# Optimization experiments

Measured on AMD Instinct MI355X. Metric: run time of the kernel, lower is better.

Reference implementation:

```python
"""Hybrid decoder layer: conditioned macaron SwiGLU FFNs around a parallel-branch token mixer.

One layer (DEPTH layers in general), all mixers causal:
  h = x + 0.5 * gate1(c) * SwiGLU_1(adaLN_1(RMSNorm(x), c))
  u = adaLN_2(RMSNorm(h), c)
  [q_sb,k_sb,v_sb | q_dn,k_dn,v_dn,z_dn,b_dn,a_dn | r_sb,r_dn] = u @ W_in   (one combined projection)
  y_sb = Up_sb(StickBreakingAttention(QKNorm(q_sb), QKNorm(k_sb), v_sb))   (8 heads x 64)
  y_dn = Up_dn(GatedDeltaNet(conv+silu(q,k,v), beta, decay, out-gate z))     (4 heads x 128)
  h = h + gate2(c) * W_out(sigmoid(r_sb) * y_sb + sigmoid(r_dn) * y_dn)
  out = h + 0.5 * gate3(c) * SwiGLU_2(adaLN_3(RMSNorm(h), c))
Inputs: x (BATCH, SEQ, D_MODEL), c (BATCH, D_MODEL), per-layer weights stacked on a leading DEPTH axis.
Output: (BATCH, SEQ, D_MODEL).
"""
import jax, jax.numpy as jnp
from jax import lax
import numpy as np

D_MODEL = 1024
BATCH = 8
SEQ = 2048
DEPTH = 1

SB_HEADS = 8
SB_HEAD_DIM = 64
SB_BLOCK = 128
DN_HEADS = 4
DN_KEY_DIM = 128
DN_VALUE_DIM = 128
DN_CONV = 4
DN_CHUNK = 64
D_FF = 2816
N_MOD = 9
EPS = 1e-6

SB_W = SB_HEADS * SB_HEAD_DIM
DN_QK_W = DN_HEADS * DN_KEY_DIM
DN_V_W = DN_HEADS * DN_VALUE_DIM
IN_SPLITS = (SB_W, SB_W, SB_W, DN_QK_W, DN_QK_W, DN_V_W, DN_V_W, DN_HEADS, DN_HEADS, D_MODEL, D_MODEL)
IN_WIDTH = 3 * SB_W + 2 * DN_QK_W + 2 * DN_V_W + 2 * DN_HEADS + 2 * D_MODEL


def rms_norm(x, gain):
    xf = x.astype(jnp.float32)
    y = xf * lax.rsqrt(jnp.mean(xf * xf, axis=-1, keepdims=True) + EPS)
    return (y * gain.astype(jnp.float32)).astype(x.dtype)


def l2_norm(x):
    xf = x.astype(jnp.float32)
    return xf * lax.rsqrt(jnp.sum(xf * xf, axis=-1, keepdims=True) + EPS)


def modulate(x, shift, scale):
    return x * (1.0 + scale) + shift


def swiglu(u, w_in, w_out):
    a, b = jnp.split(u @ w_in, 2, axis=-1)
    return (jax.nn.silu(a) * b) @ w_out


def causal_depthwise_conv(x, w):
    k = w.shape[0]
    return lax.conv_general_dilated(
        x, w[:, None, :].astype(x.dtype), window_strides=(1,), padding=[(k - 1, 0)],
        dimension_numbers=("NWC", "WIO", "NWC"), feature_group_count=x.shape[-1])


def stick_breaking_attention(q, k, v):
    seq = q.shape[2]
    scale = SB_HEAD_DIM ** -0.5
    outs = []
    for blk in range(seq // SB_BLOCK):
        start = blk * SB_BLOCK
        end = start + SB_BLOCK
        qb = q[:, :, start:end]
        kb = k[:, :, :end]
        vb = v[:, :, :end]
        z = jnp.einsum("bhqd,bhkd->bhqk", qb, kb, preferred_element_type=jnp.float32) * scale
        t_pos = start + jnp.arange(SB_BLOCK)[:, None]
        s_pos = jnp.arange(end)[None, :]
        causal = s_pos < t_pos
        log_beta = jax.nn.log_sigmoid(z)
        log_keep = jnp.where(causal, jax.nn.log_sigmoid(-z), 0.0)
        later = lax.cumsum(log_keep, axis=3, reverse=True) - log_keep
        w = jnp.where(causal, jnp.exp(log_beta + later), 0.0)
        outs.append(jnp.einsum("bhqk,bhkd->bhqd", w.astype(v.dtype), vb))
    return jnp.concatenate(outs, axis=2)


def gated_delta_rule_chunked(q, k, v, g, beta):
    bsz, seq, nh, dk = q.shape
    dv = v.shape[-1]
    c = DN_CHUNK
    n = seq // c
    f32 = jnp.float32
    q = q.astype(f32) * (dk ** -0.5)
    chunk = lambda a: a.astype(f32).transpose(0, 2, 1, 3).reshape(bsz, nh, n, c, a.shape[-1])
    q, k, v = chunk(q), chunk(k), chunk(v)
    g = jnp.cumsum(g.astype(f32).transpose(0, 2, 1).reshape(bsz, nh, n, c), axis=-1)
    beta = beta.astype(f32).transpose(0, 2, 1).reshape(bsz, nh, n, c)
    kb = k * beta[..., None]
    vb = v * beta[..., None]
    incl = jnp.tril(jnp.ones((c, c), dtype=bool))
    strict = jnp.tril(jnp.ones((c, c), dtype=bool), -1)
    diff = g[..., :, None] - g[..., None, :]
    decay = jnp.where(incl, jnp.exp(jnp.where(incl, diff, 0.0)), 0.0)
    lower = jnp.where(strict, jnp.einsum("bhnid,bhnjd->bhnij", kb, k) * decay, 0.0)
    rhs = jnp.concatenate([vb, kb * jnp.exp(g)[..., None]], axis=-1)
    sol = lax.linalg.triangular_solve(lower, rhs, left_side=True, lower=True, unit_diagonal=True)
    u, w = sol[..., :dv], sol[..., dv:]
    a_qk = jnp.where(incl, jnp.einsum("bhnid,bhnjd->bhnij", q, k) * decay, 0.0)

    def step(state, inp):
        q_c, k_c, u_c, w_c, g_c, a_c = inp
        v_new = u_c - jnp.matmul(w_c, state)
        o = jnp.matmul(q_c * jnp.exp(g_c)[..., None], state) + jnp.matmul(a_c, v_new)
        g_last = g_c[..., -1]
        k_dec = k_c * jnp.exp(g_last[..., None] - g_c)[..., None]
        state = state * jnp.exp(g_last)[..., None, None] + jnp.einsum("bhcd,bhce->bhde", k_dec, v_new)
        return state, o

    xs = tuple(jnp.moveaxis(a, 2, 0) for a in (q, k, u, w, g, a_qk))
    state0 = jnp.zeros((bsz, nh, dk, dv), f32)
    _, o = lax.scan(step, state0, xs)
    o = jnp.moveaxis(o, 0, 2).reshape(bsz, nh, seq, dv)
    return o.transpose(0, 2, 1, 3)


def hybrid_mixer(u, w_in, g_q_sb, g_k_sb, w_conv, a_log, dt_bias, g_dn_out, w_up_sb, w_up_dn, w_out):
    bsz, seq, _ = u.shape
    offsets = [int(o) for o in np.cumsum(IN_SPLITS)[:-1]]
    (q_sb, k_sb, v_sb, q_dn, k_dn, v_dn, z_dn, b_dn, a_dn, r_sb, r_dn) = jnp.split(u @ w_in, offsets, axis=-1)

    to_heads = lambda t: t.reshape(bsz, seq, SB_HEADS, SB_HEAD_DIM)
    q_a = rms_norm(to_heads(q_sb), g_q_sb).transpose(0, 2, 1, 3)
    k_a = rms_norm(to_heads(k_sb), g_k_sb).transpose(0, 2, 1, 3)
    v_a = to_heads(v_sb).transpose(0, 2, 1, 3)
    y_sb = stick_breaking_attention(q_a, k_a, v_a)
    y_sb = y_sb.transpose(0, 2, 1, 3).reshape(bsz, seq, SB_W) @ w_up_sb

    qkv = jax.nn.silu(causal_depthwise_conv(jnp.concatenate([q_dn, k_dn, v_dn], axis=-1), w_conv))
    q_b, k_b, v_b = jnp.split(qkv, [DN_QK_W, 2 * DN_QK_W], axis=-1)
    q_b = l2_norm(q_b.reshape(bsz, seq, DN_HEADS, DN_KEY_DIM))
    k_b = l2_norm(k_b.reshape(bsz, seq, DN_HEADS, DN_KEY_DIM))
    v_b = v_b.reshape(bsz, seq, DN_HEADS, DN_VALUE_DIM)
    beta = jax.nn.sigmoid(b_dn.astype(jnp.float32))
    g = -jnp.exp(a_log.astype(jnp.float32)) * jax.nn.softplus(a_dn.astype(jnp.float32) + dt_bias.astype(jnp.float32))
    o = gated_delta_rule_chunked(q_b, k_b, v_b, g, beta)
    o = rms_norm(o, g_dn_out) * jax.nn.silu(z_dn.reshape(bsz, seq, DN_HEADS, DN_VALUE_DIM).astype(jnp.float32))
    y_dn = o.reshape(bsz, seq, DN_V_W).astype(u.dtype) @ w_up_dn

    merged = jax.nn.sigmoid(r_sb) * y_sb + jax.nn.sigmoid(r_dn) * y_dn
    return merged @ w_out


def setup_inputs(seed: int = 0) -> dict:
    key = jax.random.key(seed)
    ks = jax.random.split(key, 24)
    nrm = lambda k, shape, fan_in: jax.random.normal(k, shape, jnp.float32) * (fan_in ** -0.5)
    gain = lambda k, shape: 1.0 + 0.02 * jax.random.normal(k, shape, jnp.float32)
    dt = jnp.exp(jax.random.uniform(ks[14], (DEPTH, DN_HEADS), jnp.float32, np.log(1e-3), np.log(1e-1)))
    return {
        "x": jax.random.normal(ks[0], (BATCH, SEQ, D_MODEL), jnp.float32),
        "c": jax.random.normal(ks[1], (BATCH, D_MODEL), jnp.float32),
        "w_ada": nrm(ks[2], (DEPTH, D_MODEL, N_MOD * D_MODEL), D_MODEL),
        "b_ada": 0.02 * jax.random.normal(ks[3], (DEPTH, N_MOD * D_MODEL), jnp.float32),
        "g_ffn1": gain(ks[4], (DEPTH, D_MODEL)),
        "w_ffn1_in": nrm(ks[5], (DEPTH, D_MODEL, 2 * D_FF), D_MODEL),
        "w_ffn1_out": nrm(ks[6], (DEPTH, D_FF, D_MODEL), D_FF),
        "g_mix": gain(ks[7], (DEPTH, D_MODEL)),
        "w_in": nrm(ks[8], (DEPTH, D_MODEL, IN_WIDTH), D_MODEL),
        "g_q_sb": gain(ks[9], (DEPTH, SB_HEAD_DIM)),
        "g_k_sb": gain(ks[10], (DEPTH, SB_HEAD_DIM)),
        "w_conv": nrm(ks[11], (DEPTH, DN_CONV, 2 * DN_QK_W + DN_V_W), DN_CONV),
        "a_log": jnp.log(jax.random.uniform(ks[12], (DEPTH, DN_HEADS), jnp.float32, 1.0, 16.0)),
        "dt_bias": dt + jnp.log(-jnp.expm1(-dt)),
        "g_dn_out": gain(ks[13], (DEPTH, DN_VALUE_DIM)),
        "w_up_sb": nrm(ks[15], (DEPTH, SB_W, D_MODEL), SB_W),
        "w_up_dn": nrm(ks[16], (DEPTH, DN_V_W, D_MODEL), DN_V_W),
        "w_out": nrm(ks[17], (DEPTH, D_MODEL, D_MODEL), D_MODEL),
        "g_ffn2": gain(ks[18], (DEPTH, D_MODEL)),
        "w_ffn2_in": nrm(ks[19], (DEPTH, D_MODEL, 2 * D_FF), D_MODEL),
        "w_ffn2_out": nrm(ks[20], (DEPTH, D_FF, D_MODEL), D_FF),
    }


def reference(x, c, w_ada, b_ada, g_ffn1, w_ffn1_in, w_ffn1_out, g_mix, w_in, g_q_sb, g_k_sb, w_conv,
              a_log, dt_bias, g_dn_out, w_up_sb, w_up_dn, w_out, g_ffn2, w_ffn2_in, w_ffn2_out):
    h = x
    cond = jax.nn.silu(c)
    for l in range(DEPTH):
        mod = cond @ w_ada[l] + b_ada[l]
        sh1, sc1, gt1, sh2, sc2, gt2, sh3, sc3, gt3 = [m[:, None, :] for m in jnp.split(mod, N_MOD, axis=-1)]
        u = modulate(rms_norm(h, g_ffn1[l]), sh1, sc1)
        h = h + 0.5 * gt1 * swiglu(u, w_ffn1_in[l], w_ffn1_out[l])
        u = modulate(rms_norm(h, g_mix[l]), sh2, sc2)
        h = h + gt2 * hybrid_mixer(u, w_in[l], g_q_sb[l], g_k_sb[l], w_conv[l], a_log[l], dt_bias[l],
                                   g_dn_out[l], w_up_sb[l], w_up_dn[l], w_out[l])
        u = modulate(rms_norm(h, g_ffn2[l]), sh3, sc3)
        h = h + 0.5 * gt3 * swiglu(u, w_ffn2_in[l], w_ffn2_out[l])
    return h.astype(x.dtype)
```

## Files before the change

### kernel.hip

```cpp
#include <hip/hip_runtime.h>
#include <hip/hip_cooperative_groups.h>
#include <cstdio>
namespace cg = cooperative_groups;

#define LAS __attribute__((address_space(3)))
typedef unsigned short bf16_t;
typedef short bf16x8 __attribute__((ext_vector_type(8)));
typedef float f32x4 __attribute__((ext_vector_type(4)));
typedef unsigned u32x4 __attribute__((ext_vector_type(4)));
typedef unsigned u32x2 __attribute__((ext_vector_type(2)));
typedef float f32x16 __attribute__((ext_vector_type(16)));
typedef float f32x2 __attribute__((ext_vector_type(2)));
typedef __bf16 nbf16x2 __attribute__((ext_vector_type(2)));

constexpr int T = 16384, D = 1024, SEQ = 2048, NB = 8, FF = 2816, NIN = 5632, INW = 5640, NMOD = 9216;
constexpr int C_QSB = 0, C_KSB = 512, C_VSB = 1024, C_QDN = 1536, C_KDN = 2048, C_VDN = 2560, C_ZDN = 3072, C_RSB = 3584, C_RDN = 4608;
constexpr float EPS = 1e-6f;
constexpr int LDS_BYTES = 131072 + 64;
constexpr size_t MiB = 1024 * 1024;
constexpr size_t WS_MOD = 0, WS_BG = 512 * 1024, WS_SS = 242 * MiB, WS_W = 2 * MiB;
constexpr size_t W_FFIN = WS_W, W_FFOUT = W_FFIN + (size_t)2 * FF * D * 2, W_IN = W_FFOUT + (size_t)D * FF * 2, W_UPSB = W_IN + (size_t)NIN * D * 2,
                 W_UPDN = W_UPSB + (size_t)D * 512 * 2, W_OUT = W_UPDN + (size_t)D * 512 * 2, W_END = W_OUT + (size_t)D * D * 2;
constexpr size_t WS_U = 34 * MiB, WS_P = 66 * MiB;
static_assert(W_END <= WS_U, "weights overflow");
// ... 266 lines not shown
    LAS float* sc = (LAS float*)lds; LAS float* red = (LAS float*)(lds + 32768);
    for (int i = tid; i < NB * D; i += 512) sc[i] = fsilu(p.in[I_C][i]);
    __syncthreads();
    const float* wa = p.in[I_WADA] + cb * 64 + lane;
    float acc[NB];
#pragma unroll
    for (int b = 0; b < NB; ++b) acc[b] = 0.f;
    for (int k = wave * 128; k < wave * 128 + 128; k += 16) {
        float w[16];
#pragma unroll
        for (int e = 0; e < 16; ++e) w[e] = wa[(size_t)(k + e) * NMOD];
#pragma unroll
        for (int b = 0; b < NB; ++b)
#pragma unroll
            for (int e4 = 0; e4 < 4; ++e4) { const f32x4 s = *(const LAS f32x4*)(sc + b * D + k + 4 * e4); acc[b] += s[0] * w[4 * e4] + s[1] * w[4 * e4 + 1] + s[2] * w[4 * e4 + 2] + s[3] * w[4 * e4 + 3]; }
    }
#pragma unroll
    for (int b = 0; b < NB; ++b) red[(wave * NB + b) * 64 + lane] = acc[b];
    __syncthreads();
    { const int b = tid >> 6; float s = p.in[I_BADA][cb * 64 + lane];
#pragma unroll
        for (int w = 0; w < 8; ++w) s += red[(w * NB + b) * 64 + lane];
        ((float*)(p.ws + WS_MOD))[b * NMOD + cb * 64 + lane] = s; }
    __syncthreads();
}

template <bool DN>
__device__ __forceinline__ void norm_mod_phase(const Params& p, LAS unsigned char* lds, const float* src, const float* gain, int midx, bf16_t* dst, int tid, int wave, int lane) {
    const float* mod = (const float*)(p.ws + WS_MOD);
    LAS float* wl = (LAS float*)lds;
    if (DN) { for (int i = tid; i < D * 8; i += 512) { const int k = i >> 3, j = i & 7; wl[8 * k + 4 * (k >> 2) + j] = p.in[I_WIN][(size_t)k * INW + C_RSB + j]; } __syncthreads(); }
    f32x4 g4[4];
#pragma unroll
    for (int j = 0; j < 4; ++j) g4[j] = ((const f32x4*)gain)[lane + 64 * j];
    for (int row = blockIdx.x * 8 + wave; row < T; row += gridDim.x * 8) {
        const int b = row >> 11;
        const f32x4* xr = (const f32x4*)(src + (size_t)row * D) + lane;
        const f32x4* shp = (const f32x4*)(mod + (size_t)b * NMOD + midx * D) + lane; const f32x4* scp = shp + D / 4;
        f32x4 v[4]; float ss = 0.f;
#pragma unroll
        for (int j = 0; j < 4; ++j) { v[j] = xr[64 * j]; ss += (v[j][0] * v[j][0] + v[j][1] * v[j][1]) + (v[j][2] * v[j][2] + v[j][3] * v[j][3]); }
        const float rstd = 1.0f / sqrtf(wave_sum(ss) * (1.f / D) + EPS);
        u32x2* o8 = (u32x2*)(dst + (size_t)row * D) + lane;
        float dot[8];
        if (DN) {
#pragma unroll
            for (int e = 0; e < 8; ++e) dot[e] = 0.f; }
#pragma unroll
        for (int j = 0; j < 4; ++j) { const f32x4 sh = shp[64 * j], sc = scp[64 * j];
            const f32x4 uu = v[j] * rstd * g4[j] * (sc + 1.0f) + sh;
            u32x2 w; w.x = pk2(uu[0], uu[1]); w.y = pk2(uu[2], uu[3]); o8[64 * j] = w;
            if (DN) {
#pragma unroll
                for (int e = 0; e < 4; ++e) { const int k = 4 * lane + 256 * j + e; const LAS f32x4* wp = (const LAS f32x4*)(wl + 8 * k + 4 * (k >> 2)); const f32x4 w0 = wp[0], w1 = wp[1];
                    dot[0] += uu[e] * w0[0]; dot[1] += uu[e] * w0[1]; dot[2] += uu[e] * w0[2]; dot[3] += uu[e] * w0[3];
                    dot[4] += uu[e] * w1[0]; dot[5] += uu[e] * w1[1]; dot[6] += uu[e] * w1[2]; dot[7] += uu[e] * w1[3]; } } }
        if (DN) {
#pragma unroll
            for (int e = 0; e < 8; ++e) dot[e] = wave_sum(dot[e]);
            float mine = dot[0];
#pragma unroll
            for (int e = 1; e < 8; ++e) mine = (lane == e) ? dot[e] : mine;
            if (lane < 8) { float r;
                if (lane < 4) r = 1.0f / (1.0f + expf(-mine));
                else { const int hh = lane - 4; const float a = mine + p.in[I_DTBIAS][hh]; const float sp = a > 20.f ? a : log1pf(expf(a)); r = -expf(p.in[I_ALOG][hh]) * sp; }
                ((float*)(p.ws + WS_BG))[(size_t)row * 8 + lane] = r; } }
    }
    if (DN) __syncthreads();
}

__device__ __forceinline__ void unpack16(const bf16_t* p, float* f) {
    const u32x4 a = ((const u32x4*)p)[0], b = ((const u32x4*)p)[1];
    f[0] = bf_lo(a.x); f[1] = bf_hi(a.x); f[2] = bf_lo(a.y); f[3] = bf_hi(a.y); f[4] = bf_lo(a.z); f[5] = bf_hi(a.z); f[6] = bf_lo(a.w); f[7] = bf_hi(a.w);
    f[8] = bf_lo(b.x); f[9] = bf_hi(b.x); f[10] = bf_lo(b.y); f[11] = bf_hi(b.y); f[12] = bf_lo(b.z); f[13] = bf_hi(b.z); f[14] = bf_lo(b.w); f[15] = bf_hi(b.w);
}
__device__ __forceinline__ void pack16(bf16_t* p, const float* f) {
    u32x4 a, b; a.x = pk2(f[0], f[1]); a.y = pk2(f[2], f[3]); a.z = pk2(f[4], f[5]); a.w = pk2(f[6], f[7]); b.x = pk2(f[8], f[9]); b.y = pk2(f[10], f[11]); b.z = pk2(f[12], f[13]); b.w = pk2(f[14], f[15]);
    ((u32x4*)p)[0] = a; ((u32x4*)p)[1] = b;
}
__device__ __forceinline__ void prep_phase(const Params& p, int wave, int lane) {
    bf16_t* P = (bf16_t*)(p.ws + WS_P); bf16_t* U = (bf16_t*)(p.ws + WS_U);
    const int ch = 16 * lane;
    float gsb[16], wcv[4][16];
    { const float* gp = (ch < 512 ? p.in[I_GQSB] : p.in[I_GKSB]) + (ch & 63); const float sc = ch < 512 ? 0.125f : 1.0f;
#pragma unroll
        for (int e = 0; e < 16; ++e) gsb[e] = gp[e] * sc;
#pragma unroll
        for (int i = 0; i < 4; ++i)
#pragma unroll
            for (int e = 0; e < 16; ++e) wcv[i][e] = p.in[I_WCONV][i * 1536 + ch + e]; }
    for (int row = blockIdx.x * 8 + wave; row < T; row += gridDim.x * 8) {
        const int tl = row & (SEQ - 1);
        { bf16_t* qp = P + (size_t)row * NIN + ch; float f[16]; unpack16(qp, f); float ss = 0.f;
#pragma unroll
            for (int e = 0; e < 16; ++e) ss += f[e] * f[e];
            ss += __shfl_xor(ss, 1); ss += __shfl_xor(ss, 2);
            const float rstd = 1.0f / sqrtf(ss * (1.f / 64.f) + EPS);
#pragma unroll
            for (int e = 0; e < 16; ++e) f[e] = f[e] * rstd * gsb[e];
            pack16(qp, f); }
        { float y[16];
#pragma unroll
            for (int e = 0; e < 16; ++e) y[e] = 0.f;
#pragma unroll
            for (int i = 0; i < 4; ++i) { if (tl - 3 + i >= 0) { float f[16]; unpack16(P + (size_t)(row - 3 + i) * NIN + C_QDN + ch, f);
#pragma unroll
                    for (int e = 0; e < 16; ++e) y[e] += wcv[i][e] * f[e]; } }
            float ss = 0.f;
#pragma unroll
            for (int e = 0; e < 16; ++e) { y[e] = fsilu(y[e]); ss += y[e] * y[e]; }
            ss += __shfl_xor(ss, 1); ss += __shfl_xor(ss, 2); ss += __shfl_xor(ss, 4);
            const float sc = (1.0f / sqrtf(ss + EPS)) * (ch < 512 ? 0.08838834764831845f : 1.0f);
#pragma unroll
            for (int e = 0; e < 16; ++e) y[e] *= sc;
            pack16(U + (size_t)row * D + ch, y); }
    }
    bf16_t* Vt = (bf16_t*)(p.ws + WS_VT);
    for (int it = blockIdx.x * 8 + wave; it < T / 16; it += gridDim.x * 8) {
        const int row0 = it * 16, b = row0 >> 11, tl0 = row0 & (SEQ - 1), c8 = lane * 8, hd = c8 >> 6, d0 = c8 & 63;
        u32x4 w[16];
#pragma unroll
        for (int r = 0; r < 16; ++r) w[r] = *(const u32x4*)(P + (size_t)(row0 + r) * NIN + C_VSB + c8);
#pragma unroll
        for (int e = 0; e < 8; ++e) {
            unsigned o[8];
#pragma unroll
            for (int i = 0; i < 8; ++i) {
                const int p0 = 2 * i, p1 = 2 * i + 1;
                const int k0 = 8 * ((p0 >> 2) & 1) + 4 * (p0 >> 3) + (p0 & 3), k1 = 8 * ((p1 >> 2) & 1) + 4 * (p1 >> 3) + (p1 & 3);
                const unsigned a0 = w[k0][e >> 1], a1 = w[k1][e >> 1];
                const unsigned lo = (e & 1) ? (a0 >> 16) : (a0 & 0xffffu), hi = (e & 1) ? (a1 & 0xffff0000u) : (a1 << 16);
                o[i] = lo | hi; }
            bf16_t* dst = Vt + ((size_t)(b * 8 + hd) * 64 + d0 + e) * SEQ + tl0;
            ((u32x4*)dst)[0] = (u32x4){o[0], o[1], o[2], o[3]}; ((u32x4*)dst)[1] = (u32x4){o[4], o[5], o[6], o[7]}; }
    }
}

__device__ __forceinline__ void attn_item_mfma(bf16_t* P, const bf16_t* Vt, int bh, int qt, int lane) {
    asm volatile("" : "+v"(lane));
    const int b = bh >> 3, h = bh & 7, ql = lane & 31, hh = lane >> 5, q0 = qt * 32;
    bf16_t* qrow = P + (size_t)(b * SEQ + q0 + ql) * NIN + C_QSB + h * 64;
    bf16x8 qf[4];
#pragma unroll
    for (int s = 0; s < 4; ++s) qf[s] = *(const bf16x8*)(qrow + 16 * s + 8 * hh);
    f32x16 o0, o1;
#pragma unroll
    for (int i = 0; i < 16; ++i) { o0[i] = 0.f; o1[i] = 0.f; }
    float R = 1.0f;
    const bf16_t* kb = P + (size_t)(b * SEQ + ql) * NIN + C_KSB + h * 64 + 8 * hh;
    const bf16_t* vb = Vt + ((size_t)bh * 64 + ql) * SEQ + 8 * hh;
    bf16x8 kf[4], vf[4];
#pragma unroll
    for (int s = 0; s < 4; ++s) kf[s] = *(const bf16x8*)(kb + (size_t)q0 * NIN + 16 * s);
#pragma unroll
    for (int j = 0; j < 4; ++j) vf[j] = *(const bf16x8*)(vb + (size_t)(j >> 1) * 32 * SEQ + q0 + 16 * (j & 1));
#pragma unroll 1
    for (int kt = qt; kt >= 0; --kt) {
        f32x16 z;
#pragma unroll
        for (int i = 0; i < 16; ++i) z[i] = 0.f;
#pragma unroll
        for (int s = 0; s < 4; ++s) z = __builtin_amdgcn_mfma_f32_32x32x16_bf16(kf[s], qf[s], z, 0, 0, 0);
        bf16x8 vc[4];
#pragma unroll
        for (int j = 0; j < 4; ++j) vc[j] = vf[j];
        { const int kn = (kt > 0 ? kt - 1 : 0) * 32;
#pragma unroll
            for (int s = 0; s < 4; ++s) kf[s] = *(const bf16x8*)(kb + (size_t)kn * NIN + 16 * s);
#pragma unroll
            for (int j = 0; j < 4; ++j) vf[j] = *(const bf16x8*)(vb + (size_t)(j >> 1) * 32 * SEQ + kn + 16 * (j & 1)); }
        float sg[16], m[16];
        const bool diag = (kt == qt);
#pragma unroll
        for (int i = 0; i < 16; ++i) { const float zz = z[i]; const float e = __builtin_amdgcn_exp2f(-1.4426950408889634f * fabsf(zz)); const float r = __builtin_amdgcn_rcpf(1.0f + e); const float er = e * r;
            float sig = zz >= 0.f ? r : er, mm = zz >= 0.f ? er : r;
            if (diag) { const bool act = ((i & 3) + 8 * (i >> 2) + 4 * hh) < ql; sig = act ? sig : 0.f; mm = act ? mm : 1.0f; }
            sg[i] = sig; m[i] = mm; }
        float g[4], gp[4];
#pragma unroll
        for (int bq = 0; bq < 4; ++bq) { g[bq] = (m[4 * bq] * m[4 * bq + 1]) * (m[4 * bq + 2] * m[4 * bq + 3]); gp[bq] = __shfl_xor(g[bq], 32); }
        float outer[4]; float tb = R;
#pragma unroll
        for (int bq = 3; bq >= 0; --bq) { outer[bq] = tb * (hh == 0 ? gp[bq] : 1.0f); tb *= g[bq] * gp[bq]; }
        R = tb;
        float w[16];
#pragma unroll
        for (int bq = 0; bq < 4; ++bq) { const float s3 = outer[bq], s2 = s3 * m[4 * bq + 3], s1 = s2 * m[4 * bq + 2], s0 = s1 * m[4 * bq + 1];
            w[4 * bq + 3] = sg[4 * bq + 3] * s3; w[4 * bq + 2] = sg[4 * bq + 2] * s2; w[4 * bq + 1] = sg[4 * bq + 1] * s1; w[4 * bq] = sg[4 * bq] * s0; }
        bf16x8 wf[2];
#pragma unroll
        for (int s2 = 0; s2 < 2; ++s2) { const u32x4 pw = {cpk2(w[8 * s2], w[8 * s2 + 1]), cpk2(w[8 * s2 + 2], w[8 * s2 + 3]), cpk2(w[8 * s2 + 4], w[8 * s2 + 5]), cpk2(w[8 * s2 + 6], w[8 * s2 + 7])}; wf[s2] = __builtin_bit_cast(bf16x8, pw); }
        o0 = __builtin_amdgcn_mfma_f32_32x32x16_bf16(vc[0], wf[0], o0, 0, 0, 0); o0 = __builtin_amdgcn_mfma_f32_32x32x16_bf16(vc[1], wf[1], o0, 0, 0, 0);
        o1 = __builtin_amdgcn_mfma_f32_32x32x16_bf16(vc[2], wf[0], o1, 0, 0, 0); o1 = __builtin_amdgcn_mfma_f32_32x32x16_bf16(vc[3], wf[1], o1, 0, 0, 0);
    }
#pragma unroll
    for (int bq = 0; bq < 4; ++bq) {
        u32x2 w0 = {cpk2(o0[4 * bq], o0[4 * bq + 1]), cpk2(o0[4 * bq + 2], o0[4 * bq + 3])}, w1 = {cpk2(o1[4 * bq], o1[4 * bq + 1]), cpk2(o1[4 * bq + 2], o1[4 * bq + 3])};
        *(u32x2*)(qrow + 8 * bq + 4 * hh) = w0; *(u32x2*)(qrow + 32 + 8 * bq + 4 * hh) = w1; }
}
__device__ __forceinline__ size_t slotU(size_t t0, int h, int colbase, int f) { return (t0 + (size_t)(f >> 7)) * D + colbase + h * 128 + (f & 127); }
__device__ __forceinline__ size_t slotP(size_t t0, int h, int colbase, int f) { return (t0 + (size_t)(f >> 7)) * NIN + colbase + h * 128 + (f & 127); }
__device__ __forceinline__ int permpos(int x) { const int k = x & 15; return (x & ~15) + 8 * ((k >> 2) & 1) + 4 * (k >> 3) + (k & 3); }
__device__ __forceinline__ int crow(int r, int hh) { return (r & 3) + 8 * (r >> 2) + 4 * hh; }
__device__ __forceinline__ bf16x8 pack8(const f32x16& x, int s2) {
    const u32x4 pw = {cpk2(x[8 * s2], x[8 * s2 + 1]), cpk2(x[8 * s2 + 2], x[8 * s2 + 3]), cpk2(x[8 * s2 + 4], x[8 * s2 + 5]), cpk2(x[8 * s2 + 6], x[8 * s2 + 7])};
    return __builtin_bit_cast(bf16x8, pw);
}
#define MFMA32(a, b, c) __builtin_amdgcn_mfma_f32_32x32x16_bf16((a), (b), (c), 0, 0, 0)
constexpr int PT = 72, PQ = 136, PL = 68, PB = 40;
constexpr int CP_GC = 0, CP_BT = 256, CP_LS = 1024, CP_TU = CP_LS + 64 * PL * 4, CP_TW = CP_TU + 64 * PT * 2, CP_KT = CP_TW + 64 * PT * 2, CP_VT = CP_KT + 128 * PT * 2,
              CP_QS = CP_VT + 128 * PT * 2, CP_KS = CP_QS + 64 * PQ * 2, CP_AQ = CP_KS + 64 * PQ * 2, CP_L21 = CP_AQ + 64 * PT * 2, CP_TCM = CP_L21 + 32 * PB * 2, CP_T22 = CP_TCM + 32 * PB * 2, CP_END = CP_T22 + 32 * PB * 2;
static_assert(CP_END <= 131072, "chunk prep LDS");
__device__ __forceinline__ void gdn_chunk_prep(const Params& p, LAS unsigned char* lds, int item, int tid, int wave, int lane) {
    asm volatile("" : "+v"(tid), "+v"(lane));
    const int bh = item >> 5, n = item & 31, b = bh >> 2, h = bh & 3, ql = lane & 31, hh = lane >> 5;
    const size_t t0 = (size_t)b * SEQ + n * 64;
    bf16_t* P = (bf16_t*)(p.ws + WS_P); bf16_t* U = (bf16_t*)(p.ws + WS_U); const float* BG = (const float*)(p.ws + WS_BG);
    LAS float* gcS = (LAS float*)(lds + CP_GC); LAS float* btS = (LAS float*)(lds + CP_BT);
    LAS float* LS = (LAS float*)(lds + CP_LS);
    LAS bf16_t* TuS = (LAS bf16_t*)(lds + CP_TU); LAS bf16_t* TwS = (LAS bf16_t*)(lds + CP_TW);
    LAS bf16_t* kT = (LAS bf16_t*)(lds + CP_KT); LAS bf16_t* vT = (LAS bf16_t*)(lds + CP_VT); LAS bf16_t* qS = (LAS bf16_t*)(lds + CP_QS); LAS bf16_t* kS = (LAS bf16_t*)(lds + CP_KS);
    LAS bf16_t* AQ = (LAS bf16_t*)(lds + CP_AQ); LAS bf16_t* L21b = (LAS bf16_t*)(lds + CP_L21); LAS bf16_t* Tcm = (LAS bf16_t*)(lds + CP_TCM); LAS bf16_t* T22r = (LAS bf16_t*)(lds + CP_T22);
    if (tid < 64) { float x = BG[(t0 + tid) * 8 + 4 + h];
#pragma unroll
        for (int o = 1; o < 64; o <<= 1) { const float y = __shfl_up(x, o); if (lane >= o) x += y; }
        gcS[tid] = x; btS[tid] = BG[(t0 + tid) * 8 + h]; }
    { const int tok = tid >> 3, c16 = (tid & 7) * 16;
        const u32x4 ka = *(const u32x4*)(U + (t0 + tok) * D + 512 + h * 128 + c16), kb = *(const u32x4*)(U + (t0 + tok) * D + 512 + h * 128 + c16 + 8);
        const u32x4 qa = *(const u32x4*)(U + (t0 + tok) * D + h * 128 + c16), qb = *(const u32x4*)(U + (t0 + tok) * D + h * 128 + c16 + 8);
        u32x4 xv[4][2];
#pragma unroll
        for (int i = 0; i < 4; ++i) { const bool ok = n * 64 + tok - 3 + i >= 0; const bf16_t* vp = P + (t0 + tok - 3 + i) * NIN + C_VDN + h * 128 + c16;
            xv[i][0] = ok ? *(const u32x4*)vp : (u32x4){0u, 0u, 0u, 0u}; xv[i][1] = ok ? *(const u32x4*)(vp + 8) : (u32x4){0u, 0u, 0u, 0u}; }
        *(LAS u32x4*)(kS + tok * PQ + c16) = ka; *(LAS u32x4*)(kS + tok * PQ + c16 + 8) = kb;
        *(LAS u32x4*)(qS + tok * PQ + c16) = qa; *(LAS u32x4*)(qS + tok * PQ + c16 + 8) = qb;
        const unsigned kw[8] = {ka.x, ka.y, ka.z, ka.w, kb.x, kb.y, kb.z, kb.w};
#pragma unroll
        for (int e = 0; e < 8; ++e) { kT[(c16 + 2 * e) * PT + tok] = (bf16_t)(kw[e] & 0xffffu); kT[(c16 + 2 * e + 1) * PT + tok] = (bf16_t)(kw[e] >> 16); }
        float y[16];
#pragma unroll
        for (int e = 0; e < 16; ++e) y[e] = 0.f;
#pragma unroll
        for (int i = 0; i < 4; ++i) { const float* wp = p.in[I_WCONV] + i * 1536 + 1024 + h * 128 + c16;
            const unsigned xw[8] = {xv[i][0].x, xv[i][0].y, xv[i][0].z, xv[i][0].w, xv[i][1].x, xv[i][1].y, xv[i][1].z, xv[i][1].w};
#pragma unroll
            for (int e = 0; e < 8; ++e) { y[2 * e] += wp[2 * e] * bf_lo(xw[e]); y[2 * e + 1] += wp[2 * e + 1] * bf_hi(xw[e]); } }
#pragma unroll
        for (int e = 0; e < 16; ++e) vT[(c16 + e) * PT + tok] = f2bf(fsilu(y[e])); }
    __syncthreads();
    if (wave == 0) {
        bf16x8 kf[2][8];
#pragma unroll
        for (int t = 0; t < 2; ++t)
#pragma unroll
            for (int ks = 0; ks < 8; ++ks) kf[t][ks] = *(const LAS bf16x8*)(kS + (32 * t + ql) * PQ + 16 * ks + 8 * hh);
#pragma unroll
        for (int tt = 0; tt < 3; ++tt) { const int it = tt == 0 ? 0 : 1, jt = tt == 2 ? 1 : 0;
            f32x16 acc;
#pragma unroll
            for (int r = 0; r < 16; ++r) acc[r] = 0.f;
#pragma unroll
            for (int ks = 0; ks < 8; ++ks) acc = MFMA32(kf[it][ks], kf[jt][ks], acc);
            const int j = 32 * jt + ql; const float gj = gcS[j];
#pragma unroll
            for (int r = 0; r < 16; ++r) { const int i = 32 * it + crow(r, hh); const float l = (j < i) ? btS[i] * acc[r] * fexp(gcS[i] - gj) : 0.f;
                if (it != jt) L21b[(i - 32) * PB + j] = f2bf(l); else LS[i * PL + j] = l; } }
    } else if (wave < 4) {
        const int jt = wave == 3 ? 1 : 0, it = wave == 1 ? 0 : 1;
        f32x16 acc;
#pragma unroll
        for (int r = 0; r < 16; ++r) acc[r] = 0.f;
#pragma unroll
        for (int ks = 0; ks < 8; ++ks) acc = MFMA32(*(const LAS bf16x8*)(kS + (32 * jt + ql) * PQ + 16 * ks + 8 * hh), *(const LAS bf16x8*)(qS + (32 * it + ql) * PQ + 16 * ks + 8 * hh), acc);
        const int i = 32 * it + ql; const float gi = gcS[i];
#pragma unroll
        for (int r = 0; r < 16; ++r) { const int j = 32 * jt + crow(r, hh); acc[r] = (j <= i) ? acc[r] * fexp(gi - gcS[j]) : 0.f; }
#pragma unroll
// ... 216 lines not shown
        sum = 0u; cnt = 0u; mine = 0u;
#pragma unroll
        for (unsigned j = 0; j < 16; ++j) { const unsigned c = xb_ld(&bar[XB_XCNT(j)]); sum += c; cnt += (c > 0u) ? 1u : 0u; mine = (j == x) ? c : mine; }
        if (sum == G) break;
        __builtin_amdgcn_s_sleep(1);
        if ((++sp & 255u) == 0u) { if (xb_ld(&bar[XB_TMO])) break; if (sp > XB_SPIN_CAP) { atomicAdd(&bar[XB_TMO], 1u); break; } }
    }
    nloc = mine > 0u ? mine : 1u; nx = cnt > 0u ? cnt : 1u;
}
__device__ __forceinline__ void xcd_barrier(const XcdBarrier& b) {
    asm volatile("s_waitcnt vmcnt(0)" ::: "memory");
    __syncthreads();
    if (threadIdx.x == 0) {
        unsigned* bar = b.bar;
        __builtin_amdgcn_s_waitcnt(0);
        unsigned nloc = b.st[0], nx = b.st[1];
        if (nloc == 0u) { xcd_barrier_complete(bar, b.x, nloc, nx); b.st[0] = nloc; b.st[1] = nx; }
        const unsigned old = xb_add(&bar[XB_XSUB(b.x)], 1u);
        const unsigned gen = old / nloc;
        if (old + 1u == (gen + 1u) * nloc) {
            __builtin_amdgcn_fence(__ATOMIC_RELEASE, "agent");
            asm volatile("s_waitcnt vmcnt(0)" ::: "memory");
            const unsigned og = xb_add(&bar[XB_TOP], 1u);
            const unsigned tg = og / nx;
            if (og + 1u == (tg + 1u) * nx) xb_add(&bar[XB_TOPGEN], 1u);
            else XB_SPIN(xb_ld(&bar[XB_TOPGEN]) == tg, bar);
            __builtin_amdgcn_fence(__ATOMIC_ACQUIRE, "agent");
            xb_add(&bar[XB_XGEN(b.x)], 1u);
            asm volatile("s_waitcnt vmcnt(0)" ::: "memory");
        } else {
            XB_SPIN(xb_ld(&bar[XB_XGEN(b.x)]) == gen, bar);
            __builtin_amdgcn_fence(__ATOMIC_ACQUIRE, "agent");
            asm volatile("s_waitcnt vmcnt(0)" ::: "memory");
        }
    }
    __syncthreads();
}

#ifndef PHMASK
#define PHMASK 0xFFFF
#endif
#define PH(n) ((PHMASK >> (n)) & 1)
#ifndef PROBE
#define PROBE 0
#endif
#define REP(g) for (int _rep = 0; _rep < ((PROBE == (g)) ? 2 : 1); ++_rep)
__global__ void __launch_bounds__(512, 2) fwd_megakernel(Params p) {
    extern __shared__ __attribute__((aligned(16))) unsigned char lds_raw[];
    LAS unsigned char* lds = (LAS unsigned char*)lds_raw;
    cg::grid_group grid = cg::this_grid();
    const int tid = threadIdx.x, lane = tid & 63, wave = __builtin_amdgcn_readfirstlane(tid >> 6);
    const int G = gridDim.x, gw = wave * G + blockIdx.x, ngw = G * 8;
    unsigned char* ws = p.ws;
    bf16_t* U = (bf16_t*)(ws + WS_U); bf16_t* P = (bf16_t*)(ws + WS_P);
    const float* mod = (const float*)(ws + WS_MOD);
    LAS float* scr = (LAS float*)(lds + wave * 16384);

    unsigned* barw = (unsigned*)(ws + WS_BAR);
    volatile LAS unsigned* bst = (volatile LAS unsigned*)(lds + 131072);
    if (tid < 2) bst[tid] = 0u;
    __syncthreads();
    if (p.ws == nullptr) grid.sync();
    const XcdBarrier xbar = xcd_barrier_post(barw, bst);
    REP(1) { if (PH(0)) for (int it = blockIdx.x; it < NMOD / 64; it += G) mod_item(p, lds, it, tid, wave, lane);
    if (PH(0)) ffn_weight_items(p.in[I_WFFN1IN], p.in[I_WFFN1OUT], (bf16_t*)(ws + W_FFIN), (bf16_t*)(ws + W_FFOUT), scr, gw, ngw, lane);
    if (PH(0)) mixer_weight_items(p, scr, gw, ngw, lane); __syncthreads(); }
    xcd_barrier(xbar);
    if (PROBE == 3) for (int i = 0; i < 16; ++i) xcd_barrier(xbar);
    REP(1) if (PH(1)) norm_mod_phase<false>(p, lds, p.in[I_X], p.in[I_GFFN1], 0, U, tid, wave, lane);
    xcd_barrier(xbar);
    REP(2) if (PH(2)) run_gemm(lds, U, D, (const bf16_t*)(ws + W_FFIN), 2 * FF, D, EpiSwiGLU{P, FF});
    xcd_barrier(xbar);
    REP(2) if (PH(3)) run_gemm(lds, P, FF, (const bf16_t*)(ws + W_FFOUT), D, FF, EpiResid{p.in[I_X], p.out, mod + 2 * D, 0.5f});
    xcd_barrier(xbar);
    REP(1) if (PH(4)) norm_mod_phase<true>(p, lds, p.out, p.in[I_GMIX], 3, U, tid, wave, lane);
    xcd_barrier(xbar);
    REP(2) if (PH(5)) run_gemm(lds, U, D, (const bf16_t*)(ws + W_IN), NIN, D, EpiBf16{P, NIN});
    xcd_barrier(xbar);
    if (PH(6)) prep_phase(p, wave, lane);
    xcd_barrier(xbar);
    if (PH(7)) for (int it = blockIdx.x; it < 1024; it += G) gdn_chunk_prep(p, lds, it, tid, wave, lane);
    xcd_barrier(xbar);
    if (PH(15)) for (int it = blockIdx.x; it < 32; it += G) gdn_scan_block(p, lds, it, tid, wave, lane);
    if (PH(8)) { unsigned* ctr = (unsigned*)(ws + WS_CTR);
        for (;;) { unsigned idx = 0; if (lane == 0) idx = atomicAdd(ctr, 1u); idx = __builtin_amdgcn_readfirstlane(idx);
            if (idx >= 4096u) break;
            attn_item_mfma(P, (const bf16_t*)(ws + WS_VT), (int)(idx & 63u), 63 - (int)(idx >> 6), lane); } }
    xcd_barrier(xbar);
    if (PH(9)) gdn_finalize_phase(p, wave, lane);
    xcd_barrier(xbar);
    if (PH(10)) run_gemm(lds, P + C_QSB, NIN, (const bf16_t*)(ws + W_UPSB), D, 1024, EpiGateFused{P + C_RSB, P + C_RDN, U}, 8, (C_VDN - C_QSB) * 2 - 8 * 128);
    xcd_barrier(xbar);
    if (PH(11)) run_gemm(lds, U, D, (const bf16_t*)(ws + W_OUT), D, D, EpiResid{p.out, p.out, mod + 5 * D, 1.0f});
    xcd_barrier(xbar);
    REP(1) if (PH(12)) norm_mod_phase<false>(p, lds, p.out, p.in[I_GFFN2], 6, U, tid, wave, lane);
    __syncthreads();
    if (PH(12)) ffn_weight_items(p.in[I_WFFN2IN], p.in[I_WFFN2OUT], (bf16_t*)(ws + W_FFIN), (bf16_t*)(ws + W_FFOUT), scr, gw, ngw, lane);
    xcd_barrier(xbar);
    REP(2) if (PH(13)) run_gemm(lds, U, D, (const bf16_t*)(ws + W_FFIN), 2 * FF, D, EpiSwiGLU{P, FF});
    xcd_barrier(xbar);
    if (PH(14)) run_gemm(lds, P, FF, (const bf16_t*)(ws + W_FFOUT), D, FF, EpiResid{p.out, p.out, mod + 8 * D, 0.5f});
}

extern "C" void kernel_launch(void* const* d_in, const int* in_sizes, int n_in, void* d_out, int out_size, void* d_ws, size_t ws_size, hipStream_t stream) {
    static int grid_blocks = 0;
    if (!grid_blocks) {
        int dev = 0, cus = 0, per_cu = 0;
        (void)hipGetDevice(&dev);
        (void)hipDeviceGetAttribute(&cus, hipDeviceAttributeMultiprocessorCount, dev);
        (void)hipFuncSetAttribute((const void*)fwd_megakernel, hipFuncAttributeMaxDynamicSharedMemorySize, LDS_BYTES);
        (void)hipOccupancyMaxActiveBlocksPerMultiprocessor(&per_cu, (const void*)fwd_megakernel, 512, LDS_BYTES);
        if (per_cu < 1) { fprintf(stderr, "occupancy query says %d blocks/CU\n", per_cu); per_cu = 1; }
        grid_blocks = cus;
    }
    Params p{};
    for (int i = 0; i < N_IN; ++i) p.in[i] = (const float*)d_in[i];
    p.out = (float*)d_out; p.ws = (unsigned char*)d_ws;
    (void)hipMemsetAsync((char*)d_ws + WS_CTR, 0, (WS_BAR - WS_CTR) + XCD_BAR_WORDS * 4, stream);
    void* args[] = {&p};
    hipError_t e = hipLaunchCooperativeKernel((const void*)fwd_megakernel, dim3(grid_blocks), dim3(512), args, LDS_BYTES, stream);
    if (e != hipSuccess) fprintf(stderr, "cooperative launch failed: %s (grid %d)\n", hipGetErrorString(e), grid_blocks);
}
```

Baseline: 1.331 ms.

## Pipeline stick-breaking attention QK tiles and use per-XCD work queues

The attention loop is software-pipelined: the QK MFMA for the next key tile is issued before the sigmoid/stick-breaking math for the current tile, with K and V prefetched two tiles ahead. The diagonal mask moves into a template specialisation so off-diagonal tiles skip it. The log2(e) factor is folded into the Q normalisation scale, which allows a simpler exp2-based sigmoid, and the cross-half exchange uses permlane32_swap instead of a shuffle. Work items are now taken from eight per-XCD atomic counters so each XCD handles its own batch's heads, aiming for better L2 locality. Risks: the non-abs sigmoid form can overflow for large negative logits, more registers are live, and the extra counters must be zeroed somewhere.

After: 1.317 ms. About the same (-1.1%).

```diff
diff --git a/kernel.hip b/kernel.hip
--- a/kernel.hip
+++ b/kernel.hip
@@ -372,7 +372,7 @@
     bf16_t* P = (bf16_t*)(p.ws + WS_P); bf16_t* U = (bf16_t*)(p.ws + WS_U);
     const int ch = 16 * lane;
     float gsb[16], wcv[4][16];
-    { const float* gp = (ch < 512 ? p.in[I_GQSB] : p.in[I_GKSB]) + (ch & 63); const float sc = ch < 512 ? 0.125f : 1.0f;
+    { const float* gp = (ch < 512 ? p.in[I_GQSB] : p.in[I_GKSB]) + (ch & 63); const float sc = ch < 512 ? 0.18033688011112042f : 1.0f;
 #pragma unroll
         for (int e = 0; e < 16; ++e) gsb[e] = gp[e] * sc;
 #pragma unroll
@@ -426,6 +426,35 @@
     }
 }
 
+__device__ __forceinline__ float xlane32(float x, int hh) {
+    const unsigned xi = __builtin_bit_cast(unsigned, x);
+    const u32x2 r = __builtin_amdgcn_permlane32_swap(xi, xi, false, false);
+    return __builtin_bit_cast(float, hh ? r.x : r.y);
+}
+template <bool DIAG>
+__device__ __forceinline__ void attn_tile(const f32x16& z, const bf16x8 (&vc)[4], f32x16& o0, f32x16& o1, float& R, int ql, int hh) {
+    float sg[16], m[16];
+#pragma unroll
+    for (int i = 0; i < 16; ++i) { const float e = __builtin_amdgcn_exp2f(-z[i]); float sig = __builtin_amdgcn_rcpf(1.0f + e); float mm = e * sig;
+        if (DIAG) { const bool act = ((i & 3) + 8 * (i >> 2) + 4 * hh) < ql; sig = act ? sig : 0.f; mm = act ? mm : 1.0f; }
+        sg[i] = sig; m[i] = mm; }
+    float g[4], gp[4];
+#pragma unroll
+    for (int bq = 0; bq < 4; ++bq) { g[bq] = (m[4 * bq] * m[4 * bq + 1]) * (m[4 * bq + 2] * m[4 * bq + 3]); gp[bq] = xlane32(g[bq], hh); }
+    float outer[4]; float tb = R;
+#pragma unroll
+    for (int bq = 3; bq >= 0; --bq) { outer[bq] = hh == 0 ? tb * gp[bq] : tb; tb *= g[bq] * gp[bq]; }
+    R = tb;
+    float w[16];
+#pragma unroll
+    for (int bq = 0; bq < 4; ++bq) { const float s3 = outer[bq], s2 = s3 * m[4 * bq + 3], s1 = s2 * m[4 * bq + 2], s0 = s1 * m[4 * bq + 1];
+        w[4 * bq + 3] = sg[4 * bq + 3] * s3; w[4 * bq + 2] = sg[4 * bq + 2] * s2; w[4 * bq + 1] = sg[4 * bq + 1] * s1; w[4 * bq] = sg[4 * bq] * s0; }
+    bf16x8 wf[2];
+#pragma unroll
+    for (int s2 = 0; s2 < 2; ++s2) { const u32x4 pw = {cpk2(w[8 * s2], w[8 * s2 + 1]), cpk2(w[8 * s2 + 2], w[8 * s2 + 3]), cpk2(w[8 * s2 + 4], w[8 * s2 + 5]), cpk2(w[8 * s2 + 6], w[8 * s2 + 7])}; wf[s2] = __builtin_bit_cast(bf16x8, pw); }
+    o0 = __builtin_amdgcn_mfma_f32_32x32x16_bf16(vc[0], wf[0], o0, 0, 0, 0); o0 = __builtin_amdgcn_mfma_f32_32x32x16_bf16(vc[1], wf[1], o0, 0, 0, 0);
+    o1 = __builtin_amdgcn_mfma_f32_32x32x16_bf16(vc[2], wf[0], o1, 0, 0, 0); o1 = __builtin_amdgcn_mfma_f32_32x32x16_bf16(vc[3], wf[1], o1, 0, 0, 0);
+}
 __device__ __forceinline__ void attn_item_mfma(bf16_t* P, const bf16_t* Vt, int bh, int qt, int lane) {
     asm volatile("" : "+v"(lane));
     const int b = bh >> 3, h = bh & 7, ql = lane & 31, hh = lane >> 5, q0 = qt * 32;
@@ -439,50 +468,34 @@
     float R = 1.0f;
     const bf16_t* kb = P + (size_t)(b * SEQ + ql) * NIN + C_KSB + h * 64 + 8 * hh;
     const bf16_t* vb = Vt + ((size_t)bh * 64 + ql) * SEQ + 8 * hh;
-    bf16x8 kf[4], vf[4];
-#pragma unroll
-    for (int s = 0; s < 4; ++s) kf[s] = *(const bf16x8*)(kb + (size_t)q0 * NIN + 16 * s);
-#pragma unroll
-    for (int j = 0; j < 4; ++j) vf[j] = *(const bf16x8*)(vb + (size_t)(j >> 1) * 32 * SEQ + q0 + 16 * (j & 1));
+    bf16x8 kf[4], vf[4], vn[4];
+#define AT_LOADK(k0_) do { _Pragma("unroll") for (int s = 0; s < 4; ++s) kf[s] = *(const bf16x8*)(kb + (size_t)(k0_) * NIN + 16 * s); } while (0)
+#define AT_LOADV(dst, k0_) do { _Pragma("unroll") for (int j = 0; j < 4; ++j) dst[j] = *(const bf16x8*)(vb + (size_t)(j >> 1) * 32 * SEQ + (k0_) + 16 * (j & 1)); } while (0)
+#define AT_QK(zz) do { _Pragma("unroll") for (int i = 0; i < 16; ++i) zz[i] = 0.f; _Pragma("unroll") for (int s = 0; s < 4; ++s) zz = __builtin_amdgcn_mfma_f32_32x32x16_bf16(kf[s], qf[s], zz, 0, 0, 0); } while (0)
+    f32x16 zc, zn;
+    AT_LOADK(q0); AT_LOADV(vf, q0);
+    AT_QK(zc);
+    { const int k1 = (qt > 0 ? qt - 1 : 0) * 32; AT_LOADK(k1); AT_LOADV(vn, k1); }
+    { AT_QK(zn);
+      const int k2 = (qt > 1 ? qt - 2 : 0) * 32; AT_LOADK(k2);
+      attn_tile<true>(zc, vf, o0, o1, R, ql, hh);
+      zc = zn;
+#pragma unroll
+      for (int j = 0; j < 4; ++j) vf[j] = vn[j];
+      const int k1 = (qt > 1 ? qt - 2 : 0) * 32; AT_LOADV(vn, k1); }
 #pragma unroll 1
-    for (int kt = qt; kt >= 0; --kt) {
-        f32x16 z;
-#pragma unroll
-        for (int i = 0; i < 16; ++i) z[i] = 0.f;
-#pragma unroll
-        for (int s = 0; s < 4; ++s) z = __builtin_amdgcn_mfma_f32_32x32x16_bf16(kf[s], qf[s], z, 0, 0, 0);
-        bf16x8 vc[4];
-#pragma unroll
-        for (int j = 0; j < 4; ++j) vc[j] = vf[j];
-        { const int kn = (kt > 0 ? kt - 1 : 0) * 32;
-#pragma unroll
-            for (int s = 0; s < 4; ++s) kf[s] = *(const bf16x8*)(kb + (size_t)kn * NIN + 16 * s);
-#pragma unroll
-            for (int j = 0; j < 4; ++j) vf[j] = *(const bf16x8*)(vb + (size_t)(j >> 1) * 32 * SEQ + kn + 16 * (j & 1)); }
-        float sg[16], m[16];
-        const bool diag = (kt == qt);
-#pragma unroll
-        for (int i = 0; i < 16; ++i) { const float zz = z[i]; const float e = __builtin_amdgcn_exp2f(-1.4426950408889634f * fabsf(zz)); const float r = __builtin_amdgcn_rcpf(1.0f + e); const float er = e * r;
-            float sig = zz >= 0.f ? r : er, mm = zz >= 0.f ? er : r;
-            if (diag) { const bool act = ((i & 3) + 8 * (i >> 2) + 4 * hh) < ql; sig = act ? sig : 0.f; mm = act ? mm : 1.0f; }
-            sg[i] = sig; m[i] = mm; }
-        float g[4], gp[4];
-#pragma unroll
-        for (int bq = 0; bq < 4; ++bq) { g[bq] = (m[4 * bq] * m[4 * bq + 1]) * (m[4 * bq + 2] * m[4 * bq + 3]); gp[bq] = __shfl_xor(g[bq], 32); }
-        float outer[4]; float tb = R;
-#pragma unroll
-        for (int bq = 3; bq >= 0; --bq) { outer[bq] = tb * (hh == 0 ? gp[bq] : 1.0f); tb *= g[bq] * gp[bq]; }
-        R = tb;
-        float w[16];
-#pragma unroll
-        for (int bq = 0; bq < 4; ++bq) { const float s3 = outer[bq], s2 = s3 * m[4 * bq + 3], s1 = s2 * m[4 * bq + 2], s0 = s1 * m[4 * bq + 1];
-            w[4 * bq + 3] = sg[4 * bq + 3] * s3; w[4 * bq + 2] = sg[4 * bq + 2] * s2; w[4 * bq + 1] = sg[4 * bq + 1] * s1; w[4 * bq] = sg[4 * bq] * s0; }
-        bf16x8 wf[2];
-#pragma unroll
-        for (int s2 = 0; s2 < 2; ++s2) { const u32x4 pw = {cpk2(w[8 * s2], w[8 * s2 + 1]), cpk2(w[8 * s2 + 2], w[8 * s2 + 3]), cpk2(w[8 * s2 + 4], w[8 * s2 + 5]), cpk2(w[8 * s2 + 6], w[8 * s2 + 7])}; wf[s2] = __builtin_bit_cast(bf16x8, pw); }
-        o0 = __builtin_amdgcn_mfma_f32_32x32x16_bf16(vc[0], wf[0], o0, 0, 0, 0); o0 = __builtin_amdgcn_mfma_f32_32x32x16_bf16(vc[1], wf[1], o0, 0, 0, 0);
-        o1 = __builtin_amdgcn_mfma_f32_32x32x16_bf16(vc[2], wf[0], o1, 0, 0, 0); o1 = __builtin_amdgcn_mfma_f32_32x32x16_bf16(vc[3], wf[1], o1, 0, 0, 0);
-    }
+    for (int kt = qt - 1; kt >= 0; --kt) {
+        AT_QK(zn);
+        const int k2 = (kt > 1 ? kt - 2 : 0) * 32; AT_LOADK(k2);
+        attn_tile<false>(zc, vf, o0, o1, R, ql, hh);
+        zc = zn;
+#pragma unroll
+        for (int j = 0; j < 4; ++j) vf[j] = vn[j];
+        AT_LOADV(vn, k2);
+    }
+#undef AT_LOADK
+#undef AT_LOADV
+#undef AT_QK
 #pragma unroll
     for (int bq = 0; bq < 4; ++bq) {
         u32x2 w0 = {cpk2(o0[4 * bq], o0[4 * bq + 1]), cpk2(o0[4 * bq + 2], o0[4 * bq + 3])}, w1 = {cpk2(o1[4 * bq], o1[4 * bq + 1]), cpk2(o1[4 * bq + 2], o1[4 * bq + 3])};
@@ -865,10 +878,12 @@
     if (PH(7)) for (int it = blockIdx.x; it < 1024; it += G) gdn_chunk_prep(p, lds, it, tid, wave, lane);
     xcd_barrier(xbar);
     if (PH(15)) for (int it = blockIdx.x; it < 32; it += G) gdn_scan_block(p, lds, it, tid, wave, lane);
-    if (PH(8)) { unsigned* ctr = (unsigned*)(ws + WS_CTR);
-        for (;;) { unsigned idx = 0; if (lane == 0) idx = atomicAdd(ctr, 1u); idx = __builtin_amdgcn_readfirstlane(idx);
-            if (idx >= 4096u) break;
-            attn_item_mfma(P, (const bf16_t*)(ws + WS_VT), (int)(idx & 63u), 63 - (int)(idx >> 6), lane); } }
+    if (PH(8)) {
+        const unsigned x0 = xb_xcc_id() & 7u;
+        for (unsigned dx = 0; dx < 8u; ++dx) { const unsigned x = (x0 + dx) & 7u; unsigned* ctr = (unsigned*)(ws + WS_CTR) + 64 * x;
+            for (;;) { unsigned idx = 0; if (lane == 0) idx = atomicAdd(ctr, 1u); idx = __builtin_amdgcn_readfirstlane(idx);
+                if (idx >= 512u) break;
+                attn_item_mfma(P, (const bf16_t*)(ws + WS_VT), (int)(8u * x + (idx & 7u)), 63 - (int)(idx >> 3), lane); } } }
     xcd_barrier(xbar);
     if (PH(9)) gdn_finalize_phase(p, wave, lane);
     xcd_barrier(xbar);
```
